# Performance work log

Hardware: AMD Instinct MI355X
Metric: run time of the kernel (lower is better)

The kernel has to match this reference:

```python
import math
import jax
import jax.numpy as jnp
from jax import lax
import numpy as np

D_MODEL = 4096
BATCH = 2
SEQ = 8192
DEPTH = 2

EPS = 1e-6
SSD_W = 2048
SSD_HEAD_DIM = 64
SSD_HEADS = SSD_W // SSD_HEAD_DIM
SSD_GROUPS = 8
SSD_STATE = 128
SSD_CONV = 4
SSD_CHUNK = 128
SSD_CONV_DIM = SSD_W + 2 * SSD_GROUPS * SSD_STATE
SWA_W = 1024
SWA_HEAD_DIM = 64
SWA_HEADS = SWA_W // SWA_HEAD_DIM
SWA_KV_HEADS = 4
WINDOW = 128
REL_BUCKETS = 32
REL_MAX_DIST = 128
GLA_W = 1024
GLA_HEADS = 4
GLA_DV = GLA_W // GLA_HEADS
GLA_DK = GLA_DV // 2
GLA_K_TOT = GLA_HEADS * GLA_DK
GLA_RANK = 16
GLA_TAU = 16.0
GLA_CHUNK = 64
D_MIX = SSD_W + SWA_W + GLA_W
D_FF = 11008
FFN_CONV = 3
SPLIT_SIZES = (SSD_W, SSD_CONV_DIM, SSD_HEADS,
               SWA_W, SWA_KV_HEADS * SWA_HEAD_DIM, SWA_KV_HEADS * SWA_HEAD_DIM,
               GLA_K_TOT, GLA_K_TOT, GLA_W, GLA_W, GLA_RANK)
D_IN = sum(SPLIT_SIZES)


def rmsnorm(x, w):
    xf = x.astype(jnp.float32)
    y = xf * lax.rsqrt(jnp.mean(xf * xf, axis=-1, keepdims=True) + EPS)
    return (y * w.astype(jnp.float32)).astype(x.dtype)


def causal_dwconv(x, w, b):
    K = w.shape[0]
    S = x.shape[1]
    xp = jnp.pad(x, ((0, 0), (K - 1, 0), (0, 0)))
    y = b
    for i in range(K):
        y = y + xp[:, i:i + S] * w[i]
    return y


def t5_bucket(dist):
    max_exact = REL_BUCKETS // 2
    d = jnp.maximum(dist.astype(jnp.float32), 1.0)
    large = max_exact + (jnp.log(d / max_exact) / math.log(REL_MAX_DIST / max_exact)
                         * (REL_BUCKETS - max_exact)).astype(jnp.int32)
    large = jnp.minimum(large, REL_BUCKETS - 1)
    return jnp.where(dist < max_exact, dist, large)


def t5_window_bias(rel_bias):
    qi = jnp.arange(WINDOW)[:, None]
    kj = jnp.arange(2 * WINDOW)[None, :]
    dist = jnp.clip(qi + WINDOW - kj, 0, WINDOW - 1)
    b = rel_bias[t5_bucket(dist)]
    b = jnp.transpose(b, (2, 0, 1))
    return b.reshape(SWA_KV_HEADS, SWA_HEADS // SWA_KV_HEADS, WINDOW, 2 * WINDOW).astype(jnp.float32)


def ssd_chunked(x, dt, A, Bm, Cm):
    b, s, h, p = x.shape
    g, n = Bm.shape[2], Bm.shape[3]
    r = h // g
    L = SSD_CHUNK
    c = s // L
    xd = (x * dt[..., None]).reshape(b, c, L, g, r, p)
    a_cs = jnp.cumsum((dt * A).reshape(b, c, L, g, r), axis=2)
    Bc = Bm.reshape(b, c, L, g, n)
    Cc = Cm.reshape(b, c, L, g, n)
    tril = jnp.tril(jnp.ones((L, L), bool))
    seg = a_cs[:, :, :, None] - a_cs[:, :, None, :]
    decay = jnp.exp(jnp.where(tril[:, :, None, None], seg, -jnp.inf))
    cb = jnp.einsum('bclgn,bcsgn->bclsg', Cc, Bc)
    y_diag = jnp.einsum('bclsgr,bcsgrp->bclgrp', cb[..., None] * decay, xd)
    decay_to_end = jnp.exp(a_cs[:, :, -1:] - a_cs)
    states = jnp.einsum('bcsgn,bcsgrp->bcgrpn', Bc, xd * decay_to_end[..., None])
    chunk_decay = jnp.exp(a_cs[:, :, -1])

    def step(hs, inp):
        st, dec = inp
        return hs * dec[..., None, None] + st, hs

    h0 = jnp.zeros((b, g, r, p, n), jnp.float32)
    _, prev = lax.scan(step, h0, (jnp.moveaxis(states, 1, 0), jnp.moveaxis(chunk_decay, 1, 0)))
    prev = jnp.moveaxis(prev, 0, 1)
    y_off = jnp.einsum('bclgn,bcgrpn->bclgrp', Cc, prev) * jnp.exp(a_cs)[..., None]
    return (y_diag + y_off).reshape(b, s, h, p)


def ssd_mixer(z, xbc, dt_raw, conv_w, conv_b, dt_bias, a_log, d_skip, norm_w):
    Bsz, S, _ = z.shape
    f32 = jnp.float32
    xbc = jax.nn.silu(causal_dwconv(xbc, conv_w, conv_b))
    xs, Bm, Cm = jnp.split(xbc, [SSD_W, SSD_W + SSD_GROUPS * SSD_STATE], axis=-1)
    xs = xs.astype(f32).reshape(Bsz, S, SSD_HEADS, SSD_HEAD_DIM)
    Bm = Bm.astype(f32).reshape(Bsz, S, SSD_GROUPS, SSD_STATE)
    Cm = Cm.astype(f32).reshape(Bsz, S, SSD_GROUPS, SSD_STATE)
    dt = jax.nn.softplus(dt_raw.astype(f32) + dt_bias.astype(f32))
    A = -jnp.exp(a_log.astype(f32))
    y = ssd_chunked(xs, dt, A, Bm, Cm) + xs * d_skip.astype(f32)[:, None]
    y = y.reshape(Bsz, S, SSD_W) * jax.nn.silu(z.astype(f32))
    yg = y.reshape(Bsz, S, SSD_GROUPS, SSD_W // SSD_GROUPS)
    yg = yg * lax.rsqrt(jnp.mean(yg * yg, axis=-1, keepdims=True) + EPS)
    return (yg.reshape(Bsz, S, SSD_W) * norm_w.astype(f32)).astype(z.dtype)


def swa_mixer(q, k, v, sinks, bias, norm_w):
    Bsz, S, _ = q.shape
    W = WINDOW
    nb = S // W
    G = SWA_HEADS // SWA_KV_HEADS
    f32 = jnp.float32
    qb = q.reshape(Bsz, nb, W, SWA_KV_HEADS, G, SWA_HEAD_DIM)
    k = k.reshape(Bsz, S, SWA_KV_HEADS, SWA_HEAD_DIM)
    v = v.reshape(Bsz, S, SWA_KV_HEADS, SWA_HEAD_DIM)

    def band(t):
        prev = jnp.pad(t, ((0, 0), (W, 0), (0, 0), (0, 0)))[:, :S]
        shp = (Bsz, nb, W, SWA_KV_HEADS, SWA_HEAD_DIM)
        return jnp.concatenate([prev.reshape(shp), t.reshape(shp)], axis=2)

    kb, vb = band(k), band(v)
    s = jnp.einsum('bnqhgd,bnkhd->bnhgqk', qb, kb).astype(f32) * (SWA_HEAD_DIM ** -0.5) + bias
    qi = jnp.arange(W)[:, None]
    kj = jnp.arange(2 * W)[None, :]
    dist = qi + W - kj
    valid = (dist >= 0) & (dist < W)
    valid_blk = jnp.where((jnp.arange(nb) == 0)[:, None, None], valid & (kj >= W), valid)
    s = jnp.where(valid_blk[None, :, None, None], s, -jnp.inf)
    sk = sinks.astype(f32).reshape(SWA_KV_HEADS, G)[None, None, :, :, None, None]
    m = jnp.maximum(jnp.max(s, axis=-1, keepdims=True), sk)
    p = jnp.exp(s - m)
    p = p / (jnp.sum(p, axis=-1, keepdims=True) + jnp.exp(sk - m))
    o = jnp.einsum('bnhgqk,bnkhd->bnqhgd', p.astype(v.dtype), vb).reshape(Bsz, S, SWA_W)
    return rmsnorm(o, norm_w)


def gla_mixer(q, k, v, g_out, g_lr, w_gate, b_gate, norm_w):
    Bsz, S, _ = q.shape
    L = GLA_CHUNK
    c = S // L
    f32 = jnp.float32
    log_a = jax.nn.log_sigmoid(g_lr.astype(f32) @ w_gate.astype(f32) + b_gate.astype(f32)) / GLA_TAU
    shp_k = (Bsz, c, L, GLA_HEADS, GLA_DK)
    q = q.astype(f32).reshape(shp_k) * (GLA_DK ** -0.5)
    k = k.astype(f32).reshape(shp_k)
    v = v.astype(f32).reshape(Bsz, c, L, GLA_HEADS, GLA_DV)
    b_cum = jnp.cumsum(log_a.reshape(shp_k), axis=2)
    q_dec = q * jnp.exp(b_cum)
    k_inv = k * jnp.exp(-b_cum)
    causal = jnp.tril(jnp.ones((L, L), bool))
    att = jnp.where(causal, jnp.einsum('bclhk,bcshk->bchls', q_dec, k_inv), 0.0)
    o = jnp.einsum('bchls,bcshv->bclhv', att, v)
    k_end = k * jnp.exp(b_cum[:, :, -1:] - b_cum)
    states = jnp.einsum('bcshk,bcshv->bchkv', k_end, v)
    decay = jnp.exp(b_cum[:, :, -1])

    def step(st_c, inp):
        st, dec = inp
        return st_c * dec[..., None] + st, st_c

    s0 = jnp.zeros((Bsz, GLA_HEADS, GLA_DK, GLA_DV), f32)
    _, prev = lax.scan(step, s0, (jnp.moveaxis(states, 1, 0), jnp.moveaxis(decay, 1, 0)))
    prev = jnp.moveaxis(prev, 0, 1)
    o = o + jnp.einsum('bclhk,bchkv->bclhv', q_dec, prev)
    o = o.reshape(Bsz, S, GLA_HEADS, GLA_DV)
    o = o * lax.rsqrt(jnp.mean(o * o, axis=-1, keepdims=True) + EPS) * norm_w.astype(f32)
    o = o.reshape(Bsz, S, GLA_W) * jax.nn.silu(g_out.astype(f32))
    return o.astype(g_out.dtype)


def setup_inputs(seed: int = 0) -> dict:
    key = jax.random.key(seed)
    ks = jax.random.split(key, 24)
    f32 = jnp.float32
    Ld = DEPTH

    def nrm(k, shape, scale):
        return jax.random.normal(k, shape, f32) * scale

    def gain(k, shape):
        return 1.0 + 0.02 * jax.random.normal(k, shape, f32)

    dt0 = jnp.exp(jax.random.uniform(ks[5], (Ld, SSD_HEADS), f32, math.log(1e-3), math.log(1e-1)))
    dt_bias = dt0 + jnp.log(-jnp.expm1(-dt0))
    a_log = jnp.log(jax.random.uniform(ks[6], (Ld, SSD_HEADS), f32, 1.0, 16.0))
    return {
        "x": nrm(ks[0], (BATCH, SEQ, D_MODEL), 1.0),
        "attn_norm": gain(ks[1], (Ld, D_MODEL)),
        "w_in": nrm(ks[2], (Ld, D_MODEL, D_IN), D_MODEL ** -0.5),
        "ssd_conv_w": nrm(ks[3], (Ld, SSD_CONV, SSD_CONV_DIM), SSD_CONV ** -0.5),
        "ssd_conv_b": nrm(ks[4], (Ld, SSD_CONV_DIM), 0.02),
        "ssd_dt_bias": dt_bias,
        "ssd_a_log": a_log,
        "ssd_d": 1.0 + 0.1 * jax.random.normal(ks[7], (Ld, SSD_HEADS), f32),
        "ssd_norm": gain(ks[8], (Ld, SSD_W)),
        "swa_sinks": nrm(ks[9], (Ld, SWA_HEADS), 1.0),
        "swa_norm": gain(ks[10], (Ld, SWA_W)),
        "gla_w_gate": nrm(ks[11], (Ld, GLA_RANK, GLA_K_TOT), GLA_RANK ** -0.5),
        "gla_b_gate": nrm(ks[12], (Ld, GLA_K_TOT), 0.5),
        "gla_norm": gain(ks[13], (Ld, GLA_DV)),
        "w_out": nrm(ks[14], (Ld, D_MIX, D_MODEL), D_MIX ** -0.5),
        "ffn_norm": gain(ks[15], (Ld, D_MODEL)),
        "w_gate": nrm(ks[16], (Ld, D_MODEL, D_FF), D_MODEL ** -0.5),
        "w_up": nrm(ks[17], (Ld, D_MODEL, D_FF), D_MODEL ** -0.5),
        "ffn_conv_w": nrm(ks[18], (Ld, FFN_CONV, D_FF), FFN_CONV ** -0.5),
        "ffn_conv_b": nrm(ks[19], (Ld, D_FF), 0.02),
        "w_down": nrm(ks[20], (Ld, D_FF, D_MODEL), D_FF ** -0.5),
        "rel_bias": nrm(ks[21], (REL_BUCKETS, SWA_HEADS), 0.5),
        "final_norm": gain(ks[22], (D_MODEL,)),
    }


def reference(x, attn_norm, w_in, ssd_conv_w, ssd_conv_b, ssd_dt_bias, ssd_a_log, ssd_d, ssd_norm,
              swa_sinks, swa_norm, gla_w_gate, gla_b_gate, gla_norm, w_out, ffn_norm, w_gate, w_up,
              ffn_conv_w, ffn_conv_b, w_down, rel_bias, final_norm):
    bias = t5_window_bias(rel_bias)
    split_at = [int(i) for i in np.cumsum(SPLIT_SIZES)[:-1]]
    for l in range(DEPTH):
        h = rmsnorm(x, attn_norm[l])
        proj = h @ w_in[l]
        (z, xbc, dt_raw, sq, sk, sv, gq, gk, gv, gg, glr) = jnp.split(proj, split_at, axis=-1)
        y_a = ssd_mixer(z, xbc, dt_raw, ssd_conv_w[l], ssd_conv_b[l], ssd_dt_bias[l],
                        ssd_a_log[l], ssd_d[l], ssd_norm[l])
        y_b = swa_mixer(sq, sk, sv, swa_sinks[l], bias, swa_norm[l])
        y_c = gla_mixer(gq, gk, gv, gg, glr, gla_w_gate[l], gla_b_gate[l], gla_norm[l])
        x = x + jnp.concatenate([y_a, y_b, y_c], axis=-1) @ w_out[l]
        h = rmsnorm(x, ffn_norm[l])
        gate = causal_dwconv(h @ w_gate[l], ffn_conv_w[l], ffn_conv_b[l])
        x = x + (jax.nn.silu(gate) * (h @ w_up[l])) @ w_down[l]
    return rmsnorm(x, final_norm)
```

## Files before the change

### kernel.hip

```cpp
#include <hip/hip_runtime.h>
#include <cstdio>
#include <cstdint>
namespace pg8 {
#define PG8_LAS __attribute__((address_space(3)))
typedef unsigned short bf16_t;
typedef short bf16x8 __attribute__((ext_vector_type(8)));
typedef float f32x4 __attribute__((ext_vector_type(4)));
typedef unsigned u32x4 __attribute__((ext_vector_type(4)));
constexpr int BM = 256, BK = 64, HALF = 128, HTB = HALF * BK * 2  , STAGE_BYTES = 8 * HTB, NXCD = 8, WGM = 8;

__host__ __device__ __forceinline__ int lds_byte(int r, int c) { const int st = (r >> 4) * 2 + (c >> 5), rr = r & 15, cc = c & 31, ob = rr * 64 + cc * 2; return st * 1024 + (ob ^ (((ob >> 9) & 1) << 5)); }
__host__ __device__ __forceinline__ void stage_rc(int b, int& R, int& C) { const int st = b / 1024, sb = b % 1024, swz = sb ^ (((sb >> 9) & 1) << 5); R = (st >> 1) * 16 + swz / 64; C = (st & 1) * 32 + (swz % 64) / 2; }
__host__ __device__ __forceinline__ int perm32(int rho) { const int n = rho >> 4, i = rho & 15; return 8 * (i >> 2) + 4 * n + (i & 3); }

struct Unit { int pm, pn; };
struct Gemm { const bf16_t* A; const bf16_t* Bt; int M, N, K; };

struct StaticOrder {
    int nM, nN, nwg, G, c;
    __host__ __device__ void init(int M, int N, int G_, int c_) { nM = M / BM; nN = N / BM; nwg = nM * nN; G = G_; c = c_; }
    __host__ __device__ bool next(int i, Unit& u) const {
        const long L = (long)i * G + c; if (L >= nwg) return false;
        int wgid = (int)L; { const int q = nwg / NXCD, r = nwg % NXCD, xcd = wgid % NXCD, off = wgid / NXCD; wgid = (xcd < r ? xcd * (q + 1) : r * (q + 1) + (xcd - r) * q) + off; }
        const int nig = WGM * nN, gid = wgid / nig, fm = gid * WGM, gsz = (nM - fm) < WGM ? (nM - fm) : WGM;
        u.pm = fm + ((wgid % nig) % gsz); u.pn = (wgid % nig) / gsz; return true;
    }
    __device__ __forceinline__ void a_ready(const Unit&) const {}
    __device__ __forceinline__ void done(const Unit&) const {}
};

__device__ __forceinline__ unsigned cvt_pk_bf16(float lo, float hi) { unsigned r; asm volatile("v_cvt_pk_bf16_f32 %0, %1, %2" : "=v"(r) : "v"(lo), "v"(hi)); return r; }

struct EpiBf16 {
    static constexpr bool PERM = true, AFTER_DRAIN = false;
    bf16_t* O; int ldc;
    __device__ __forceinline__ void operator()(const f32x4 (&acc)[2][2][4][2], const Unit& u, int wr, int wc, int fr, int fq) const {
        const int row0 = u.pm * BM + wr * 64 + fr; const int col0 = u.pn * BM + wc * 32 + 8 * fq;
#pragma unroll
        for (int ai = 0; ai < 2; ++ai)
#pragma unroll
            for (int m = 0; m < 4; ++m) { bf16_t* rowp = O + (size_t)(row0 + ai * HALF + m * 16) * ldc + col0;
#pragma unroll
                for (int bj = 0; bj < 2; ++bj) { const f32x4 v0 = acc[ai][bj][m][0], v1 = acc[ai][bj][m][1];
                    u32x4 w; w.x = cvt_pk_bf16(v0[0], v0[1]); w.y = cvt_pk_bf16(v0[2], v0[3]); w.z = cvt_pk_bf16(v1[0], v1[1]); w.w = cvt_pk_bf16(v1[2], v1[3]);
                    *(u32x4*)(rowp + bj * HALF) = w; } }
    }
};
struct EpiRes {
    static constexpr bool PERM = false, AFTER_DRAIN = false;
    const float* base; float* out; int ldc;
    __device__ __forceinline__ void operator()(const f32x4 (&acc)[2][2][4][2], const Unit& u, int wr, int wc, int fr, int fq) const {
        const int row0 = u.pm * BM + wr * 64 + fr, col0 = u.pn * BM + wc * 32 + 4 * fq;
#pragma unroll
        for (int ai = 0; ai < 2; ++ai)
#pragma unroll
            for (int m = 0; m < 4; ++m) { const size_t off = (size_t)(row0 + ai * HALF + m * 16) * ldc + col0;
#pragma unroll
                for (int bj = 0; bj < 2; ++bj)
#pragma unroll
                    for (int n = 0; n < 2; ++n) { const f32x4 bs = *(const f32x4*)(base + off + bj * HALF + n * 16); *(f32x4*)(out + off + bj * HALF + n * 16) = bs + acc[ai][bj][m][n]; } }
    }
};
template <class Epi, class Sched, bool ALIGN_EPI = false, bool SP2 = false>
__device__ __forceinline__ void gemm_phase(PG8_LAS unsigned char* lds, const Gemm g, const Sched& S, const Epi& E) {
    const int tid = threadIdx.x, wid = __builtin_amdgcn_readfirstlane(tid >> 6), lane = tid & 63, wr = wid >> 2, wc = wid & 3, fr = lane & 15, fq = lane >> 4;
    const int K = g.K, nt = K / BK;
    unsigned voffA[2], voffB[2];
#pragma unroll
    for (int i = 0; i < 2; ++i) { int R, C; stage_rc(tid * 16 + i * 8192, R, C); const int Rb = Epi::PERM ? ((R & ~31) + perm32(R & 31)) : R;
        voffA[i] = (unsigned)(R * K + C) * 2u; voffB[i] = (unsigned)(Rb * K + C) * 2u; }
    const size_t kstep = (size_t)(BK * 2);
    const size_t hstep = (size_t)HALF * K * 2;
    const size_t tstep = 2 * hstep;
    const unsigned ldsw = (unsigned)wid * 1024u;
    const int aoff = lds_byte(wr * 64 + fr, fq * 8), boff = lds_byte(wc * 32 + fr, fq * 8);
#define PG8_SA(b, h) (((b) * 2 + (h)) * HTB)
#define PG8_SB(b, h) ((4 + (b) * 2 + (h)) * HTB)
#define PG8_STAGE(bufoff, gbase, voff) do { _Pragma("unroll") for (int _i = 0; _i < 2; ++_i) \
// ... 104 lines not shown
constexpr int NWAVES = 8, NTHR = NWAVES * 64;
constexpr int BATCH = 2, SEQ = 8192, M = BATCH * SEQ, DM = 4096, DEPTH = 2;
constexpr int SSD_W = 2048, SSD_H = 32, SSD_CD = 4096;
constexpr int SWA_W = 1024, SWA_H = 16;
constexpr int GLA_W = 1024, GLA_KT = 512;
constexpr int DFF = 11008, DIN = 10800, DINP = 11008, DGU = 2 * DFF;
constexpr float EPS = 1e-6f;
constexpr int C_Z = 0, C_XBC = 2048, C_DT = 6144, C_SQ = 6176, C_SK = 7200, C_SV = 7456, C_GQ = 7712, C_GK = 8224, C_GV = 8736, C_GG = 9760, C_GLR = 10784;
enum { I_X = 0, I_ATTN_NORM, I_W_IN, I_SSD_CONV_W, I_SSD_CONV_B, I_SSD_DT_BIAS, I_SSD_A_LOG, I_SSD_D, I_SSD_NORM, I_SWA_SINKS, I_SWA_NORM, I_GLA_W_GATE, I_GLA_B_GATE, I_GLA_NORM,
       I_W_OUT, I_FFN_NORM, I_W_GATE, I_W_UP, I_FFN_CONV_W, I_FFN_CONV_B, I_W_DOWN, I_REL_BIAS, I_FINAL_NORM, N_IN };

constexpr size_t MiB = 1u << 20;
constexpr size_t WS_CTL = 0, CTL_ZERO_BYTES = 1 * MiB;
constexpr size_t WS_WIN = 1 * MiB;
constexpr size_t WS_WOUT = 87 * MiB;
constexpr size_t WS_WGU = 119 * MiB;
constexpr size_t WS_WDN = 291 * MiB;
constexpr size_t WS_H = 377 * MiB;
constexpr size_t WS_R = 505 * MiB;
constexpr size_t WS_PROJ = WS_R;
constexpr size_t WS_XBC = WS_R + 344 * MiB;
constexpr size_t WS_QD = WS_R + 472 * MiB;
constexpr size_t WS_KI = WS_R + 488 * MiB;
constexpr size_t WS_DT = WS_R + 520 * MiB;
constexpr size_t WS_ACS = WS_R + 522 * MiB;
constexpr size_t WS_DEC = WS_R + 524 * MiB;
constexpr size_t WS_GDEC = WS_R + 525 * MiB;
constexpr size_t WS_ST = WS_R + 528 * MiB;
constexpr size_t WS_PV = WS_R + 656 * MiB;
constexpr size_t WS_GST = WS_R + 720 * MiB;
constexpr size_t WS_GPV = WS_R + 848 * MiB;
constexpr size_t WS_OSWA = WS_R + 912 * MiB;
constexpr size_t WS_Y = WS_R + 976 * MiB;
constexpr size_t WS_GU = WS_R;
constexpr size_t WS_ACT = WS_R + 688 * MiB;
constexpr size_t WS_END = WS_R + 1104 * MiB;
static_assert(DEPTH == 2 && (size_t)DINP * DM * 2 == 86 * MiB && (size_t)DGU * DM * 2 == 172 * MiB && (size_t)M * DINP * 2 == 344 * MiB && (size_t)M * DGU * 2 == 688 * MiB, "ws map");
constexpr int CW_BAR = 4096;

constexpr int RING_BYTES = 131072;
constexpr int MISC_OFF = RING_BYTES + 320;
constexpr int LDS_BYTES = 147456;

#define GAS __attribute__((address_space(1)))
#define LAS __attribute__((address_space(3)))
typedef unsigned short bf16;
typedef unsigned v4u __attribute__((ext_vector_type(4)));
typedef unsigned v2u __attribute__((ext_vector_type(2)));
typedef float f32x4 __attribute__((ext_vector_type(4)));
typedef GAS unsigned gu32;
#define RLX_AGENT __ATOMIC_RELAXED, __HIP_MEMORY_SCOPE_AGENT
#define LDS_WAIT() asm volatile("s_waitcnt lgkmcnt(0)" ::: "memory")
__device__ __forceinline__ unsigned f2bf(float f) { unsigned u = __builtin_bit_cast(unsigned, f); return (u + 0x7fffu + ((u >> 16) & 1u)) >> 16; }
__device__ __forceinline__ unsigned pk2(float lo, float hi) { return f2bf(lo) | (f2bf(hi) << 16); }
__device__ __forceinline__ float bflo(unsigned w) { return __uint_as_float(w << 16); }
__device__ __forceinline__ float bfhi(unsigned w) { return __uint_as_float(w & 0xffff0000u); }
__device__ __forceinline__ float bf1(bf16 h) { return __uint_as_float((unsigned)h << 16); }
__device__ __forceinline__ float silu_f(float x) { return x / (1.f + __expf(-x)); }
__device__ __forceinline__ float wave_sum(float v) {
#pragma unroll
    for (int o = 1; o < 64; o <<= 1) v += __shfl_xor(v, o);
    return v;
}
template <int CTRL> __device__ __forceinline__ float dpp_f(float v) { return __int_as_float(__builtin_amdgcn_update_dpp(0, __float_as_int(v), CTRL, 0xf, 0xf, false)); }
__device__ __forceinline__ float row16_sum(float v) { v += dpp_f<0xB1>(v); v += dpp_f<0x4E>(v); v += dpp_f<0x124>(v); v += dpp_f<0x128>(v); return v; }
__device__ __forceinline__ float pair_sum(float v) { return v + dpp_f<0xB1>(v); }
#define XB_TMO      128
#define XB_XCNT(j)  (256  + 64 * (j))
#define XB_XSUB(j)  (1280 + 64 * (j))
#define XB_XGEN(j)  (2304 + 64 * (j))
// ... 39 lines not shown
        unsigned* bar = b.bar;
        __builtin_amdgcn_s_waitcnt(0);
        unsigned nloc = b.st[0], nx = b.st[1];
        if (nloc == 0u) { xcd_barrier_complete(bar, b.x, nloc, nx); b.st[0] = nloc; b.st[1] = nx; }
        const unsigned old = xb_add(&bar[XB_XSUB(b.x)], 1u);
        const unsigned gen = old / nloc;
        if (old + 1u == (gen + 1u) * nloc) {
            __builtin_amdgcn_fence(__ATOMIC_RELEASE, "agent");
            asm volatile("s_waitcnt vmcnt(0)" ::: "memory");
            const unsigned og = xb_add(&bar[XB_TOP], 1u);
            const unsigned tg = og / nx;
            if (og + 1u == (tg + 1u) * nx) xb_add(&bar[XB_TOPGEN], 1u);
            else XB_SPIN(xb_ld(&bar[XB_TOPGEN]) == tg, bar);
            __builtin_amdgcn_fence(__ATOMIC_ACQUIRE, "agent");
            xb_add(&bar[XB_XGEN(b.x)], 1u);
            asm volatile("s_waitcnt vmcnt(0)" ::: "memory");
        } else {
            XB_SPIN(xb_ld(&bar[XB_XGEN(b.x)]) == gen, bar);
            __builtin_amdgcn_fence(__ATOMIC_ACQUIRE, "agent");
            asm volatile("s_waitcnt vmcnt(0)" ::: "memory");
        }
    }
    __syncthreads();
}

struct Args { const float* in[N_IN]; float* out; unsigned char* ws; int ph_lo, ph_hi, li, pad; };
struct Ctx {
    LAS unsigned char* lds;
    int tid, lane, wave, G, bid;
    const float* const* in; float* out; unsigned char* ws;
};
__device__ const unsigned char T5_BUCKET[128] = {0, 1, 2, 3, 4, 5, 6, 7, 8, 9, 10, 11, 12, 13, 14, 15, 16, 16, 16, 17, 17, 18, 18, 18, 19, 19, 19, 20, 20, 20, 20, 21, 21, 21, 21, 22, 22, 22, 22, 22, 23, 23, 23, 23, 23, 23, 24, 24, 24, 24, 24, 24, 25, 25, 25, 25, 25, 25, 25, 26, 26, 26, 26, 26, 26, 26, 26, 27, 27, 27, 27, 27, 27, 27, 27, 27, 27, 28, 28, 28, 28, 28, 28, 28, 28, 28, 28, 29, 29, 29, 29, 29, 29, 29, 29, 29, 29, 29, 29, 30, 30, 30, 30, 30, 30, 30, 30, 30, 30, 30, 30, 30, 30, 31, 31, 31, 31, 31, 31, 31, 31, 31, 31, 31, 31, 31, 31, 31};

__device__ __forceinline__ void transpose_item(const float* W, int K, int N, bf16* WT, int row_off, LAS float* scr, int kb, int nb, int lane) {
    const int k0 = 64 * kb, n0 = 32 * nb; const int nn = n0 + (lane & 31); const bool nv = nn < N;
#pragma unroll 8
    for (int i = 0; i < 32; ++i) { const int kk = 2 * i + (lane >> 5); scr[kk * 33 + (lane & 31)] = nv ? W[(size_t)(k0 + kk) * N + nn] : 0.f; }
    LDS_WAIT(); asm volatile("" ::: "memory");
    const int c = lane & 7;
#pragma unroll
    for (int j = 0; j < 4; ++j) { const int n = (lane >> 3) + 8 * j; const LAS float* s = scr + (8 * c) * 33 + n;
        v4u o; o.x = pk2(s[0 * 33], s[1 * 33]); o.y = pk2(s[2 * 33], s[3 * 33]); o.z = pk2(s[4 * 33], s[5 * 33]); o.w = pk2(s[6 * 33], s[7 * 33]);
        *(GAS v4u*)(WT + (size_t)(row_off + n0 + n) * K + k0 + 8 * c) = o; }
    LDS_WAIT(); asm volatile("" ::: "memory");
}
__device__ __forceinline__ void convert_weights(Ctx& C, int l) {
    LAS float* scr = (LAS float*)(C.lds + C.wave * 16384);
    const int gw = C.bid * NWAVES + C.wave, NGW = C.G * NWAVES;
    constexpr int I_IN = 64 * 344, I_OUT = 64 * 128, I_G = 64 * 344, I_D = 172 * 128;
    constexpr int NITEMS = I_IN + I_OUT + 2 * I_G + I_D;
    const float* w_in = C.in[I_W_IN] + (size_t)l * DM * DIN; const float* w_out = C.in[I_W_OUT] + (size_t)l * DM * DM;
    const float* w_gate = C.in[I_W_GATE] + (size_t)l * DM * DFF; const float* w_up = C.in[I_W_UP] + (size_t)l * DM * DFF; const float* w_dn = C.in[I_W_DOWN] + (size_t)l * DFF * DM;
    bf16* WIN = (bf16*)(C.ws + WS_WIN); bf16* WOUT = (bf16*)(C.ws + WS_WOUT); bf16* WGU = (bf16*)(C.ws + WS_WGU); bf16* WDN = (bf16*)(C.ws + WS_WDN);
    for (int it = gw; it < NITEMS; it += NGW) {
        int r = it;
        if (r < I_IN) { transpose_item(w_in, DM, DIN, WIN, 0, scr, r / 344, r % 344, C.lane); continue; } r -= I_IN;
        if (r < I_OUT) { transpose_item(w_out, DM, DM, WOUT, 0, scr, r / 128, r % 128, C.lane); continue; } r -= I_OUT;
        if (r < I_G) { transpose_item(w_gate, DM, DFF, WGU, 0, scr, r / 344, r % 344, C.lane); continue; } r -= I_G;
        if (r < I_G) { transpose_item(w_up, DM, DFF, WGU, DFF, scr, r / 344, r % 344, C.lane); continue; } r -= I_G;
        transpose_item(w_dn, DFF, DM, WDN, 0, scr, r / 128, r % 128, C.lane);
    }
}
__device__ __forceinline__ void rmsnorm_row_bf16(const float* xrow, const float* w, bf16* orow, int lane) {
    const GAS f32x4* xr = (const GAS f32x4*)xrow + lane; const GAS f32x4* wr = (const GAS f32x4*)w + lane;
    f32x4 v[16]; float ss = 0.f;
#pragma unroll
    for (int j = 0; j < 16; ++j) { v[j] = xr[64 * j]; ss += (v[j].x * v[j].x + v[j].y * v[j].y) + (v[j].z * v[j].z + v[j].w * v[j].w); }
    const float rstd = 1.f / sqrtf(wave_sum(ss) * (1.f / DM) + EPS);
    GAS v2u* o8 = (GAS v2u*)orow + lane;
#pragma unroll
    for (int j = 0; j < 16; ++j) { const f32x4 g = wr[64 * j]; v2u o; o.x = pk2(v[j].x * rstd * g.x, v[j].y * rstd * g.y); o.y = pk2(v[j].z * rstd * g.z, v[j].w * rstd * g.w); o8[64 * j] = o; }
}
__device__ __forceinline__ void rmsnorm_phase(Ctx& C, const float* X, const float* w, bf16* H) {
    const int gw = C.bid * NWAVES + C.wave, NGW = C.G * NWAVES;
    for (int m = gw; m < M; m += NGW) rmsnorm_row_bf16(X + (size_t)m * DM, w, H + (size_t)m * DM, C.lane);
}
__device__ __forceinline__ void final_norm_phase(Ctx& C, float* X, const float* w) {
    const int gw = C.bid * NWAVES + C.wave, NGW = C.G * NWAVES;
    for (int m = gw; m < M; m += NGW) {
        GAS f32x4* xr = (GAS f32x4*)(X + (size_t)m * DM) + C.lane; const GAS f32x4* wr = (const GAS f32x4*)w + C.lane;
        f32x4 v[16]; float ss = 0.f;
#pragma unroll
        for (int j = 0; j < 16; ++j) { v[j] = xr[64 * j]; ss += (v[j].x * v[j].x + v[j].y * v[j].y) + (v[j].z * v[j].z + v[j].w * v[j].w); }
        const float rstd = 1.f / sqrtf(wave_sum(ss) * (1.f / DM) + EPS);
#pragma unroll
        for (int j = 0; j < 16; ++j) { const f32x4 g = wr[64 * j]; xr[64 * j] = v[j] * rstd * g; }
    }
}

typedef short bf16x8 __attribute__((ext_vector_type(8)));
typedef short s16x4 __attribute__((ext_vector_type(4)));
__device__ __forceinline__ f32x4 mfma16(bf16x8 a, bf16x8 b, f32x4 c) { return __builtin_amdgcn_mfma_f32_16x16x32_bf16(a, b, c, 0, 0, 0); }
__device__ __forceinline__ bf16x8 pack8(f32x4 lo, f32x4 hi) { v4u w; w.x = pg8::cvt_pk_bf16(lo.x, lo.y); w.y = pg8::cvt_pk_bf16(lo.z, lo.w); w.z = pg8::cvt_pk_bf16(hi.x, hi.y); w.w = pg8::cvt_pk_bf16(hi.z, hi.w); return __builtin_bit_cast(bf16x8, w); }
// ... 342 lines not shown
#pragma unroll
                    for (int r = 0; r < 4; ++r) { const int s = 32 * ks2 + 16 * t2 + 4 * hq + r; const float d = fminf(acs_l - acs[s * 4 + hh], 0.f);
                        lm[t2][r] = (s <= tl) ? cb[2 * ks2 + t2][r] * __expf(d) * dts[s * 4 + hh] : 0.f; }
                const bf16x8 pf = pack8(lm[0], lm[1]);
#pragma unroll
                for (int pt = 0; pt < 4; ++pt) ya[pt] = mfma16(trfrag(Ximg, XI_STRIDE, 32 * ks2 + 4 * hq, 32 * ks2 + 16 + 4 * hq, hh * 64 + 16 * pt, lane), pf, ya[pt]);
            }
        }
        const float Dh = C.in[I_SSD_D][l * SSD_H + 4 * g + hh];
#pragma unroll
        for (int pt = 0; pt < 4; ++pt) { const int col = hh * 64 + 16 * pt + 4 * hq; const v2u xw = *(const LAS v2u*)(Ximg + tl * XI_STRIDE + col * 2); const v2u zz = *(const GAS v2u*)(PROJ + row * DINP + C_Z + g * 256 + col);
            f32x4 v; v.x = (ya[pt].x + Dh * bflo(xw.x)) * silu_f(bflo(zz.x)); v.y = (ya[pt].y + Dh * bfhi(xw.x)) * silu_f(bfhi(zz.x)); v.z = (ya[pt].z + Dh * bflo(xw.y)) * silu_f(bflo(zz.y)); v.w = (ya[pt].w + Dh * bfhi(xw.y)) * silu_f(bfhi(zz.y));
            *(GAS f32x4*)(YT + col) = v; ssq += (v.x * v.x + v.y * v.y) + (v.z * v.z + v.w * v.w); }
    }
    ssq = xsum4(ssq);
    const float rstd = 1.f / sqrtf(ssq * (1.f / 256.f) + EPS);
    const float* ssd_norm = C.in[I_SSD_NORM] + (size_t)l * SSD_W + g * 256;
    asm volatile("s_waitcnt vmcnt(0)" ::: "memory");
#pragma unroll 4
    for (int i = 0; i < 16; ++i) { const int col = 16 * i + 4 * hq; const f32x4 gn = *(const GAS f32x4*)(ssd_norm + col); const f32x4 v = *(const GAS f32x4*)(YT + col);
        v2u ow; ow.x = pk2(v.x * rstd * gn.x, v.y * rstd * gn.y); ow.y = pk2(v.z * rstd * gn.z, v.w * rstd * gn.w); *(GAS v2u*)(Y + row * DM + g * 256 + col) = ow; }
}

__device__ __forceinline__ void mix_c1_phase(Ctx& C, int l) {
    for (int u = C.bid; u < N_SSD_CU; u += C.G) ssd_c1_unit(C, u);
    for (int u = C.bid; u < N_GLA_CU; u += C.G) gla_c1_unit(C, u);
    for (int u = C.bid; u < N_SWA_UNITS; u += C.G) swa_unit_mfma(C, l, u);
}
__device__ __forceinline__ void mix_c3_phase(Ctx& C, int l) {
    for (int u = C.bid; u < N_SSD_CU; u += C.G) ssd_c3_unit(C, l, u);
    for (int u = C.bid; u < N_GLA_CU; u += C.G) gla_c3_unit(C, l, u);
}

__device__ __forceinline__ void act_phase(Ctx& C, int l) {
    const bf16* GU = (const bf16*)(C.ws + WS_GU); bf16* ACT = (bf16*)(C.ws + WS_ACT);
    const float* cw = C.in[I_FFN_CONV_W] + (size_t)l * 3 * DFF; const float* cb = C.in[I_FFN_CONV_B] + (size_t)l * DFF;
    constexpr int NCG = DFF / 8, NRB = M / 32; constexpr long NIT = (long)NCG * NRB;
    for (long it = (long)C.bid * NTHR + C.tid; it < NIT; it += (long)C.G * NTHR) {
        const int cg = (int)(it % NCG), rb = (int)(it / NCG), c0 = 8 * cg, r0 = 32 * rb;
        float w0[8], w1[8], w2[8], bb[8];
#pragma unroll
        for (int e = 0; e < 8; ++e) { w0[e] = cw[c0 + e]; w1[e] = cw[DFF + c0 + e]; w2[e] = cw[2 * DFF + c0 + e]; bb[e] = cb[c0 + e]; }
        float g1[8], g2[8];
        const bool first = (r0 % SEQ) == 0;
        { v4u a = (v4u){0u, 0u, 0u, 0u}, b2 = (v4u){0u, 0u, 0u, 0u};
          if (!first) { a = *(const GAS v4u*)(GU + (size_t)(r0 - 1) * DGU + c0); b2 = *(const GAS v4u*)(GU + (size_t)(r0 - 2) * DGU + c0); }
          g1[0] = bflo(a.x); g1[1] = bfhi(a.x); g1[2] = bflo(a.y); g1[3] = bfhi(a.y); g1[4] = bflo(a.z); g1[5] = bfhi(a.z); g1[6] = bflo(a.w); g1[7] = bfhi(a.w);
          g2[0] = bflo(b2.x); g2[1] = bfhi(b2.x); g2[2] = bflo(b2.y); g2[3] = bfhi(b2.y); g2[4] = bflo(b2.z); g2[5] = bfhi(b2.z); g2[6] = bflo(b2.w); g2[7] = bfhi(b2.w); }
#pragma unroll 4
        for (int r = 0; r < 32; ++r) {
            const v4u gw_ = *(const GAS v4u*)(GU + (size_t)(r0 + r) * DGU + c0), uw = *(const GAS v4u*)(GU + (size_t)(r0 + r) * DGU + DFF + c0);
            float g0[8], u[8], o[8];
            g0[0] = bflo(gw_.x); g0[1] = bfhi(gw_.x); g0[2] = bflo(gw_.y); g0[3] = bfhi(gw_.y); g0[4] = bflo(gw_.z); g0[5] = bfhi(gw_.z); g0[6] = bflo(gw_.w); g0[7] = bfhi(gw_.w);
            u[0] = bflo(uw.x); u[1] = bfhi(uw.x); u[2] = bflo(uw.y); u[3] = bfhi(uw.y); u[4] = bflo(uw.z); u[5] = bfhi(uw.z); u[6] = bflo(uw.w); u[7] = bfhi(uw.w);
#pragma unroll
            for (int e = 0; e < 8; ++e) { const float gc = bb[e] + w0[e] * g2[e] + w1[e] * g1[e] + w2[e] * g0[e]; o[e] = silu_f(gc) * u[e]; g2[e] = g1[e]; g1[e] = g0[e]; }
            v4u ow; ow.x = pk2(o[0], o[1]); ow.y = pk2(o[2], o[3]); ow.z = pk2(o[4], o[5]); ow.w = pk2(o[6], o[7]);
            *(GAS v4u*)(ACT + (size_t)(r0 + r) * DFF + c0) = ow;
        }
    }
}

constexpr int PH_PER_LAYER = 11, PH_FINAL = DEPTH * PH_PER_LAYER, N_PHASES = PH_FINAL + 1;
#ifndef MK_ONE_LAUNCH
#define MK_ONE_LAUNCH 1
#endif
__global__ void __launch_bounds__(NTHR, 2) fwd_kernel(Args args) {
    extern __shared__ __attribute__((aligned(16))) unsigned char lds[];
    Ctx C;
    C.lds = (LAS unsigned char*)lds;
    C.tid = threadIdx.x; C.lane = C.tid & 63; C.wave = __builtin_amdgcn_readfirstlane(C.tid >> 6);
    C.G = gridDim.x; C.bid = blockIdx.x;
    C.in = args.in; C.out = args.out; C.ws = args.ws;
    volatile LAS unsigned* MISC = (volatile LAS unsigned*)(C.lds + MISC_OFF);
    for (int u = C.tid; u < (LDS_BYTES - RING_BYTES) / 4; u += NTHR) ((LAS unsigned*)(C.lds + RING_BYTES))[u] = 0u;
    __syncthreads();
    gu32* ctl = (gu32*)(args.ws + WS_CTL);
    XcdBarrier bar = xcd_barrier_post((unsigned*)(ctl + CW_BAR) + args.li * XCD_BAR_WORDS, MISC + 8);
    const int lo = args.ph_lo, hi = args.ph_hi;
#define IN(k) (lo <= (k) && (k) < hi)
#define SEAM(k) do { if (IN(k) && IN((k) + 1)) xcd_barrier(bar); } while (0)
    float* xres = args.out;
    bf16* H = (bf16*)(args.ws + WS_H);
#define LAYER_BODY(l) do { \
        const int pb = l * PH_PER_LAYER; \
        const float* xin = (l == 0) ? args.in[I_X] : (const float*)xres; \
        if (IN(pb + 0)) { convert_weights(C, l); rmsnorm_phase(C, xin, args.in[I_ATTN_NORM] + (size_t)l * DM, H); } \
        SEAM(pb + 0); \
        if (IN(pb + 1)) { \
            pg8::Gemm g{H, (const bf16*)(args.ws + WS_WIN), M, DINP, DM}; pg8::StaticOrder S; S.init(M, DINP, C.G, C.bid); \
            pg8::EpiBf16 E{(bf16*)(args.ws + WS_PROJ), DINP}; \
            pg8::gemm_phase<pg8::EpiBf16, pg8::StaticOrder, true, true>(C.lds, g, S, E); \
        } \
        SEAM(pb + 1); \
        if (IN(pb + 2)) prep_phase(C, l); \
        SEAM(pb + 2); \
        if (IN(pb + 3)) mix_c1_phase(C, l); \
        SEAM(pb + 3); \
        if (IN(pb + 4)) scan_phase(C); \
        SEAM(pb + 4); \
        if (IN(pb + 5)) mix_c3_phase(C, l); \
        SEAM(pb + 5); \
        if (IN(pb + 6)) { \
            pg8::Gemm g{(const bf16*)(args.ws + WS_Y), (const bf16*)(args.ws + WS_WOUT), M, DM, DM}; pg8::StaticOrder S; S.init(M, DM, C.G, C.bid); \
            pg8::EpiRes E{xin, xres, DM}; \
            pg8::gemm_phase<pg8::EpiRes, pg8::StaticOrder, true, true>(C.lds, g, S, E); \
        } \
        SEAM(pb + 6); \
        if (IN(pb + 7)) rmsnorm_phase(C, xres, args.in[I_FFN_NORM] + (size_t)l * DM, H); \
        SEAM(pb + 7); \
        if (IN(pb + 8)) { \
            pg8::Gemm g{H, (const bf16*)(args.ws + WS_WGU), M, DGU, DM}; pg8::StaticOrder S; S.init(M, DGU, C.G, C.bid); \
            pg8::EpiBf16 E{(bf16*)(args.ws + WS_GU), DGU}; \
            pg8::gemm_phase<pg8::EpiBf16, pg8::StaticOrder, true, true>(C.lds, g, S, E); \
        } \
        SEAM(pb + 8); \
        if (IN(pb + 9)) act_phase(C, l); \
        SEAM(pb + 9); \
        if (IN(pb + 10)) { \
            pg8::Gemm g{(const bf16*)(args.ws + WS_ACT), (const bf16*)(args.ws + WS_WDN), M, DM, DFF}; pg8::StaticOrder S; S.init(M, DM, C.G, C.bid); \
            pg8::EpiRes E{xres, xres, DM}; \
            pg8::gemm_phase<pg8::EpiRes, pg8::StaticOrder, true, true>(C.lds, g, S, E); \
        } \
        SEAM(pb + 10); \
     \
    } while (0)
    LAYER_BODY(0);
    LAYER_BODY(1);
#undef LAYER_BODY
    if (IN(PH_FINAL)) final_norm_phase(C, xres, args.in[I_FINAL_NORM]);
#undef IN
#undef SEAM
}

extern "C" void kernel_launch(void* const* d_in, const int* in_sizes, int n_in, void* d_out, int out_size, void* d_ws, size_t ws_size, hipStream_t stream) {
    static int grid = 0;
    if (grid == 0) {
        if (n_in != N_IN || out_size != M * DM || ws_size < WS_END) { fprintf(stderr, "kernel_launch: unexpected shapes (n_in %d, out %d, ws %zu < %zu)\n", n_in, out_size, ws_size, (size_t)WS_END); grid = -1; return; }
        int dev = 0, cus = 0, per_cu = 0;
        if (hipGetDevice(&dev) != hipSuccess || hipDeviceGetAttribute(&cus, hipDeviceAttributeMultiprocessorCount, dev) != hipSuccess) { grid = -1; return; }
        if (hipFuncSetAttribute((const void*)fwd_kernel, hipFuncAttributeMaxDynamicSharedMemorySize, LDS_BYTES) != hipSuccess) { fprintf(stderr, "kernel_launch: hipFuncSetAttribute failed\n"); grid = -1; return; }
        if (hipOccupancyMaxActiveBlocksPerMultiprocessor(&per_cu, (const void*)fwd_kernel, NTHR, LDS_BYTES) != hipSuccess || per_cu < 1) { fprintf(stderr, "kernel_launch: occupancy query says %d\n", per_cu); (void)hipGetLastError(); grid = -1; return; }
        grid = cus;
    }
    if (grid < 0) return;
    if (hipMemsetAsync((char*)d_ws + WS_CTL, 0, CTL_ZERO_BYTES, stream) != hipSuccess) return;
    Args a{};
    for (int i = 0; i < N_IN; ++i) a.in[i] = (const float*)d_in[i];
    a.out = (float*)d_out; a.ws = (unsigned char*)d_ws; a.pad = 0;
#if MK_ONE_LAUNCH
// ... 8 lines not shown
```

Baseline: 13.07 ms.

## Fuse FFN conv+SiLU gating into gate/up GEMM epilogue; pipeline weight conversion

Gate and up weight columns are interleaved per 256-column tile so that a single GEMM tile holds matching gate and up outputs. The epilogue then applies the causal depthwise conv3 using DPP cross-lane shifts, computes silu(gate)*up and writes the bf16 activation directly. This removes the separate full-size gate/up intermediate and its later reread. Rows at 64-row block boundaries, whose conv taps cross lanes or blocks, are saved as fp32 halo rows and recomputed in a small fixup phase. Separately, the weight transpose/convert loop is software-pipelined with double register buffers so that global loads overlap the LDS transpose. The cost is a more complex epilogue and boundary bookkeeping that must stay correct.

```diff
diff --git a/kernel.hip b/kernel.hip
--- a/kernel.hip
+++ b/kernel.hip
@@ -44,6 +44,38 @@
                 for (int bj = 0; bj < 2; ++bj) { const f32x4 v0 = acc[ai][bj][m][0], v1 = acc[ai][bj][m][1];
                     u32x4 w; w.x = cvt_pk_bf16(v0[0], v0[1]); w.y = cvt_pk_bf16(v0[2], v0[3]); w.z = cvt_pk_bf16(v1[0], v1[1]); w.w = cvt_pk_bf16(v1[2], v1[3]);
                     *(u32x4*)(rowp + bj * HALF) = w; } }
+    }
+};
+template <int CTRL> __device__ __forceinline__ float dpp_old(float old, float v) { return __int_as_float(__builtin_amdgcn_update_dpp(__float_as_int(old), __float_as_int(v), CTRL, 0xf, 0xf, false)); }
+struct EpiGateUp {
+    static constexpr bool PERM = true, AFTER_DRAIN = false;
+    bf16_t* ACT; const float* cw; const float* cb; float* HTG; float* HTU; float* HBG; int dff;
+    __device__ __forceinline__ void operator()(const f32x4 (&acc)[2][2][4][2], const Unit& u, int wr, int wc, int fr, int fq) const {
+        const int j0 = u.pn * 128 + wc * 32 + 8 * fq;
+        float w0[8], w1[8], w2[8], bb[8];
+#pragma unroll
+        for (int h = 0; h < 2; ++h) { const f32x4 a = *(const f32x4*)(cw + j0 + 4 * h), b = *(const f32x4*)(cw + dff + j0 + 4 * h), c = *(const f32x4*)(cw + 2 * dff + j0 + 4 * h), d = *(const f32x4*)(cb + j0 + 4 * h);
+#pragma unroll
+            for (int e = 0; e < 4; ++e) { w0[4 * h + e] = a[e]; w1[4 * h + e] = b[e]; w2[4 * h + e] = c[e]; bb[4 * h + e] = d[e]; } }
+#pragma unroll
+        for (int ai = 0; ai < 2; ++ai) {
+            const int rowb = u.pm * BM + ai * HALF + wr * 64; const size_t blk = (size_t)(rowb >> 6);
+#pragma unroll
+            for (int m = 0; m < 4; ++m) {
+                const int row = rowb + 16 * m + fr; float o[8];
+#pragma unroll
+                for (int n = 0; n < 2; ++n)
+#pragma unroll
+                    for (int e = 0; e < 4; ++e) { const int k = 4 * n + e; const float g0 = acc[ai][0][m][n][e], up = acc[ai][1][m][n][e]; const float gp = m > 0 ? acc[ai][0][m > 0 ? m - 1 : 0][n][e] : 0.f;
+                        const float g1 = dpp_old<0x111>(dpp_old<0x121>(0.f, gp), g0), g2 = dpp_old<0x112>(dpp_old<0x122>(0.f, gp), g0);
+                        const float gc = bb[k] + w0[k] * g2 + w1[k] * g1 + w2[k] * g0; o[k] = gc / (1.f + __expf(-gc)) * up; }
+                u32x4 w; w.x = cvt_pk_bf16(o[0], o[1]); w.y = cvt_pk_bf16(o[2], o[3]); w.z = cvt_pk_bf16(o[4], o[5]); w.w = cvt_pk_bf16(o[6], o[7]);
+                *(u32x4*)(ACT + (size_t)row * dff + j0) = w;
+                if (m == 0 && fr < 2) { float* pg = HTG + (blk * 2 + fr) * dff + j0; float* pu = HTU + (blk * 2 + fr) * dff + j0;
+                    *(f32x4*)pg = acc[ai][0][0][0]; *(f32x4*)(pg + 4) = acc[ai][0][0][1]; *(f32x4*)pu = acc[ai][1][0][0]; *(f32x4*)(pu + 4) = acc[ai][1][0][1]; }
+                if (m == 3 && fr >= 14) { float* pg = HBG + (blk * 2 + (fr - 14)) * dff + j0; *(f32x4*)pg = acc[ai][0][3][0]; *(f32x4*)(pg + 4) = acc[ai][0][3][1]; }
+            }
+        }
     }
 };
 struct EpiRes {
@@ -214,10 +246,10 @@
 constexpr size_t WS_GPV = WS_R + 848 * MiB;
 constexpr size_t WS_OSWA = WS_R + 912 * MiB;
 constexpr size_t WS_Y = WS_R + 976 * MiB;
-constexpr size_t WS_GU = WS_R;
 constexpr size_t WS_ACT = WS_R + 688 * MiB;
+constexpr size_t WS_HTG = WS_R + 1032 * MiB, WS_HTU = WS_R + 1054 * MiB, WS_HBG = WS_R + 1076 * MiB;
 constexpr size_t WS_END = WS_R + 1104 * MiB;
-static_assert(DEPTH == 2 && (size_t)DINP * DM * 2 == 86 * MiB && (size_t)DGU * DM * 2 == 172 * MiB && (size_t)M * DINP * 2 == 344 * MiB && (size_t)M * DGU * 2 == 688 * MiB, "ws map");
+static_assert(DEPTH == 2 && (size_t)DINP * DM * 2 == 86 * MiB && (size_t)DGU * DM * 2 == 172 * MiB && (size_t)M * DINP * 2 == 344 * MiB , "ws map");
 constexpr int CW_BAR = 4096;
 
 constexpr int RING_BYTES = 131072;
@@ -323,33 +355,52 @@
 };
 __device__ const unsigned char T5_BUCKET[128] = {0, 1, 2, 3, 4, 5, 6, 7, 8, 9, 10, 11, 12, 13, 14, 15, 16, 16, 16, 17, 17, 18, 18, 18, 19, 19, 19, 20, 20, 20, 20, 21, 21, 21, 21, 22, 22, 22, 22, 22, 23, 23, 23, 23, 23, 23, 24, 24, 24, 24, 24, 24, 25, 25, 25, 25, 25, 25, 25, 26, 26, 26, 26, 26, 26, 26, 26, 27, 27, 27, 27, 27, 27, 27, 27, 27, 27, 28, 28, 28, 28, 28, 28, 28, 28, 28, 28, 29, 29, 29, 29, 29, 29, 29, 29, 29, 29, 29, 29, 30, 30, 30, 30, 30, 30, 30, 30, 30, 30, 30, 30, 30, 30, 31, 31, 31, 31, 31, 31, 31, 31, 31, 31, 31, 31, 31, 31, 31};
 
-__device__ __forceinline__ void transpose_item(const float* W, int K, int N, bf16* WT, int row_off, LAS float* scr, int kb, int nb, int lane) {
-    const int k0 = 64 * kb, n0 = 32 * nb; const int nn = n0 + (lane & 31); const bool nv = nn < N;
-#pragma unroll 8
-    for (int i = 0; i < 32; ++i) { const int kk = 2 * i + (lane >> 5); scr[kk * 33 + (lane & 31)] = nv ? W[(size_t)(k0 + kk) * N + nn] : 0.f; }
+struct TItem { const float* src; bf16* dst; int N, K, nvalid; };
+__device__ __forceinline__ TItem titem_decode(Ctx& C, int l, int it) {
+    constexpr int I_IN = 64 * 344, I_OUT = 64 * 128, I_G = 64 * 344;
+    TItem t; int r = it, kb, nb;
+    if (r < I_IN) { kb = r / 344; nb = r % 344; t.N = DIN; t.K = DM; t.src = C.in[I_W_IN] + (size_t)l * DM * DIN; t.dst = (bf16*)(C.ws + WS_WIN) + (size_t)(32 * nb) * DM; }
+    else if ((r -= I_IN) < I_OUT) { kb = r / 128; nb = r % 128; t.N = DM; t.K = DM; t.src = C.in[I_W_OUT] + (size_t)l * DM * DM; t.dst = (bf16*)(C.ws + WS_WOUT) + (size_t)(32 * nb) * DM; }
+    else if ((r -= I_OUT) < I_G) { kb = r / 344; nb = r % 344; t.N = DFF; t.K = DM; t.src = C.in[I_W_GATE] + (size_t)l * DM * DFF; t.dst = (bf16*)(C.ws + WS_WGU) + (size_t)(256 * (nb >> 2) + 32 * (nb & 3)) * DM; }
+    else if ((r -= I_G) < I_G) { kb = r / 344; nb = r % 344; t.N = DFF; t.K = DM; t.src = C.in[I_W_UP] + (size_t)l * DM * DFF; t.dst = (bf16*)(C.ws + WS_WGU) + (size_t)(256 * (nb >> 2) + 128 + 32 * (nb & 3)) * DM; }
+    else { r -= I_G; kb = r / 128; nb = r % 128; t.N = DM; t.K = DFF; t.src = C.in[I_W_DOWN] + (size_t)l * DFF * DM; t.dst = (bf16*)(C.ws + WS_WDN) + (size_t)(32 * nb) * DFF; }
+    t.src += (size_t)(64 * kb) * t.N + 32 * nb; t.dst += 64 * kb;
+    const int rem = t.N - 32 * nb; t.nvalid = rem >= 32 ? 32 : (rem > 0 ? rem : 0);
+    return t;
+}
+__device__ __forceinline__ void titem_load(const TItem& t, float (&v)[32], int lane) {
+    const bool nv = (lane & 31) < t.nvalid; const float* p = t.src + (size_t)(lane >> 5) * t.N + (lane & 31);
+#pragma unroll
+    for (int i = 0; i < 32; ++i) v[i] = nv ? p[(size_t)(2 * i) * t.N] : 0.f;
+}
+__device__ __forceinline__ void titem_store(const TItem& t, const float (&v)[32], LAS float* scr, int lane) {
+#pragma unroll
+    for (int i = 0; i < 32; ++i) scr[(2 * i + (lane >> 5)) * 33 + (lane & 31)] = v[i];
     LDS_WAIT(); asm volatile("" ::: "memory");
     const int c = lane & 7;
 #pragma unroll
     for (int j = 0; j < 4; ++j) { const int n = (lane >> 3) + 8 * j; const LAS float* s = scr + (8 * c) * 33 + n;
         v4u o; o.x = pk2(s[0 * 33], s[1 * 33]); o.y = pk2(s[2 * 33], s[3 * 33]); o.z = pk2(s[4 * 33], s[5 * 33]); o.w = pk2(s[6 * 33], s[7 * 33]);
-        *(GAS v4u*)(WT + (size_t)(row_off + n0 + n) * K + k0 + 8 * c) = o; }
+        *(GAS v4u*)(t.dst + (size_t)n * t.K + 8 * c) = o; }
     LDS_WAIT(); asm volatile("" ::: "memory");
 }
 __device__ __forceinline__ void convert_weights(Ctx& C, int l) {
     LAS float* scr = (LAS float*)(C.lds + C.wave * 16384);
     const int gw = C.bid * NWAVES + C.wave, NGW = C.G * NWAVES;
-    constexpr int I_IN = 64 * 344, I_OUT = 64 * 128, I_G = 64 * 344, I_D = 172 * 128;
-    constexpr int NITEMS = I_IN + I_OUT + 2 * I_G + I_D;
-    const float* w_in = C.in[I_W_IN] + (size_t)l * DM * DIN; const float* w_out = C.in[I_W_OUT] + (size_t)l * DM * DM;
-    const float* w_gate = C.in[I_W_GATE] + (size_t)l * DM * DFF; const float* w_up = C.in[I_W_UP] + (size_t)l * DM * DFF; const float* w_dn = C.in[I_W_DOWN] + (size_t)l * DFF * DM;
-    bf16* WIN = (bf16*)(C.ws + WS_WIN); bf16* WOUT = (bf16*)(C.ws + WS_WOUT); bf16* WGU = (bf16*)(C.ws + WS_WGU); bf16* WDN = (bf16*)(C.ws + WS_WDN);
-    for (int it = gw; it < NITEMS; it += NGW) {
-        int r = it;
-        if (r < I_IN) { transpose_item(w_in, DM, DIN, WIN, 0, scr, r / 344, r % 344, C.lane); continue; } r -= I_IN;
-        if (r < I_OUT) { transpose_item(w_out, DM, DM, WOUT, 0, scr, r / 128, r % 128, C.lane); continue; } r -= I_OUT;
-        if (r < I_G) { transpose_item(w_gate, DM, DFF, WGU, 0, scr, r / 344, r % 344, C.lane); continue; } r -= I_G;
-        if (r < I_G) { transpose_item(w_up, DM, DFF, WGU, DFF, scr, r / 344, r % 344, C.lane); continue; } r -= I_G;
-        transpose_item(w_dn, DFF, DM, WDN, 0, scr, r / 128, r % 128, C.lane);
+    constexpr int NITEMS = 64 * 344 * 3 + 64 * 128 + 172 * 128;
+    int it = gw; if (it >= NITEMS) return;
+    TItem cur = titem_decode(C, l, it); float va[32], vb[32];
+    titem_load(cur, va, C.lane);
+    for (;;) {
+        int nx = it + NGW; TItem tn = cur; const bool hn = nx < NITEMS;
+        if (hn) { tn = titem_decode(C, l, nx); titem_load(tn, vb, C.lane); }
+        titem_store(cur, va, scr, C.lane);
+        if (!hn) break;
+        nx += NGW; const bool hn2 = nx < NITEMS; TItem t2 = tn;
+        if (hn2) { t2 = titem_decode(C, l, nx); titem_load(t2, va, C.lane); }
+        titem_store(tn, vb, scr, C.lane);
+        if (!hn2) break;
+        cur = t2; it = nx;
     }
 }
 __device__ __forceinline__ void rmsnorm_row_bf16(const float* xrow, const float* w, bf16* orow, int lane) {
@@ -758,32 +809,21 @@
     for (int u = C.bid; u < N_GLA_CU; u += C.G) gla_c3_unit(C, l, u);
 }
 
-__device__ __forceinline__ void act_phase(Ctx& C, int l) {
-    const bf16* GU = (const bf16*)(C.ws + WS_GU); bf16* ACT = (bf16*)(C.ws + WS_ACT);
+__device__ __forceinline__ void act_fixup_phase(Ctx& C, int l) {
+    bf16* ACT = (bf16*)(C.ws + WS_ACT); const float* HTG = (const float*)(C.ws + WS_HTG); const float* HTU = (const float*)(C.ws + WS_HTU); const float* HBG = (const float*)(C.ws + WS_HBG);
     const float* cw = C.in[I_FFN_CONV_W] + (size_t)l * 3 * DFF; const float* cb = C.in[I_FFN_CONV_B] + (size_t)l * DFF;
-    constexpr int NCG = DFF / 8, NRB = M / 32; constexpr long NIT = (long)NCG * NRB;
-    for (long it = (long)C.bid * NTHR + C.tid; it < NIT; it += (long)C.G * NTHR) {
-        const int cg = (int)(it % NCG), rb = (int)(it / NCG), c0 = 8 * cg, r0 = 32 * rb;
-        float w0[8], w1[8], w2[8], bb[8];
-#pragma unroll
-        for (int e = 0; e < 8; ++e) { w0[e] = cw[c0 + e]; w1[e] = cw[DFF + c0 + e]; w2[e] = cw[2 * DFF + c0 + e]; bb[e] = cb[c0 + e]; }
-        float g1[8], g2[8];
-        const bool first = (r0 % SEQ) == 0;
-        { v4u a = (v4u){0u, 0u, 0u, 0u}, b2 = (v4u){0u, 0u, 0u, 0u};
-          if (!first) { a = *(const GAS v4u*)(GU + (size_t)(r0 - 1) * DGU + c0); b2 = *(const GAS v4u*)(GU + (size_t)(r0 - 2) * DGU + c0); }
-          g1[0] = bflo(a.x); g1[1] = bfhi(a.x); g1[2] = bflo(a.y); g1[3] = bfhi(a.y); g1[4] = bflo(a.z); g1[5] = bfhi(a.z); g1[6] = bflo(a.w); g1[7] = bfhi(a.w);
-          g2[0] = bflo(b2.x); g2[1] = bfhi(b2.x); g2[2] = bflo(b2.y); g2[3] = bfhi(b2.y); g2[4] = bflo(b2.z); g2[5] = bfhi(b2.z); g2[6] = bflo(b2.w); g2[7] = bfhi(b2.w); }
-#pragma unroll 4
-        for (int r = 0; r < 32; ++r) {
-            const v4u gw_ = *(const GAS v4u*)(GU + (size_t)(r0 + r) * DGU + c0), uw = *(const GAS v4u*)(GU + (size_t)(r0 + r) * DGU + DFF + c0);
-            float g0[8], u[8], o[8];
-            g0[0] = bflo(gw_.x); g0[1] = bfhi(gw_.x); g0[2] = bflo(gw_.y); g0[3] = bfhi(gw_.y); g0[4] = bflo(gw_.z); g0[5] = bfhi(gw_.z); g0[6] = bflo(gw_.w); g0[7] = bfhi(gw_.w);
-            u[0] = bflo(uw.x); u[1] = bfhi(uw.x); u[2] = bflo(uw.y); u[3] = bfhi(uw.y); u[4] = bflo(uw.z); u[5] = bfhi(uw.z); u[6] = bflo(uw.w); u[7] = bfhi(uw.w);
-#pragma unroll
-            for (int e = 0; e < 8; ++e) { const float gc = bb[e] + w0[e] * g2[e] + w1[e] * g1[e] + w2[e] * g0[e]; o[e] = silu_f(gc) * u[e]; g2[e] = g1[e]; g1[e] = g0[e]; }
-            v4u ow; ow.x = pk2(o[0], o[1]); ow.y = pk2(o[2], o[3]); ow.z = pk2(o[4], o[5]); ow.w = pk2(o[6], o[7]);
-            *(GAS v4u*)(ACT + (size_t)(r0 + r) * DFF + c0) = ow;
-        }
+    constexpr int NC4 = DFF / 4, NIT = (M / 64) * 2 * NC4;
+    for (int it = C.bid * NTHR + C.tid; it < NIT; it += C.G * NTHR) {
+        const int c4 = it % NC4, ri = it / NC4, i = ri & 1, blk = ri >> 1, c0 = 4 * c4; const bool first = (blk % (SEQ / 64)) == 0;
+        const f32x4 z4 = (f32x4){0.f, 0.f, 0.f, 0.f};
+        const f32x4 g0 = *(const GAS f32x4*)(HTG + ((size_t)blk * 2 + i) * DFF + c0), up = *(const GAS f32x4*)(HTU + ((size_t)blk * 2 + i) * DFF + c0);
+        const f32x4 pb1 = first ? z4 : *(const GAS f32x4*)(HBG + ((size_t)(blk - 1) * 2 + 1) * DFF + c0), pb0 = first ? z4 : *(const GAS f32x4*)(HBG + ((size_t)(blk - 1) * 2 + 0) * DFF + c0);
+        const f32x4 g1 = i ? *(const GAS f32x4*)(HTG + ((size_t)blk * 2 + 0) * DFF + c0) : pb1, g2 = i ? pb1 : pb0;
+        const f32x4 w0 = *(const GAS f32x4*)(cw + c0), w1 = *(const GAS f32x4*)(cw + DFF + c0), w2 = *(const GAS f32x4*)(cw + 2 * DFF + c0), bb = *(const GAS f32x4*)(cb + c0);
+        f32x4 o;
+#pragma unroll
+        for (int e = 0; e < 4; ++e) { const float gc = bb[e] + w0[e] * g2[e] + w1[e] * g1[e] + w2[e] * g0[e]; o[e] = silu_f(gc) * up[e]; }
+        v2u ow; ow.x = pk2(o.x, o.y); ow.y = pk2(o.z, o.w); *(GAS v2u*)(ACT + (size_t)(64 * blk + i) * DFF + c0) = ow;
     }
 }
 
@@ -837,11 +877,11 @@
         SEAM(pb + 7); \
         if (IN(pb + 8)) { \
             pg8::Gemm g{H, (const bf16*)(args.ws + WS_WGU), M, DGU, DM}; pg8::StaticOrder S; S.init(M, DGU, C.G, C.bid); \
-            pg8::EpiBf16 E{(bf16*)(args.ws + WS_GU), DGU}; \
-            pg8::gemm_phase<pg8::EpiBf16, pg8::StaticOrder, true, true>(C.lds, g, S, E); \
+            pg8::EpiGateUp E{(bf16*)(args.ws + WS_ACT), args.in[I_FFN_CONV_W] + (size_t)l * 3 * DFF, args.in[I_FFN_CONV_B] + (size_t)l * DFF, (float*)(args.ws + WS_HTG), (float*)(args.ws + WS_HTU), (float*)(args.ws + WS_HBG), DFF}; \
+            pg8::gemm_phase<pg8::EpiGateUp, pg8::StaticOrder, true, true>(C.lds, g, S, E); \
         } \
         SEAM(pb + 8); \
-        if (IN(pb + 9)) act_phase(C, l); \
+        if (IN(pb + 9)) act_fixup_phase(C, l); \
         SEAM(pb + 9); \
         if (IN(pb + 10)) { \
             pg8::Gemm g{(const bf16*)(args.ws + WS_ACT), (const bf16*)(args.ws + WS_WDN), M, DM, DFF}; pg8::StaticOrder S; S.init(M, DM, C.G, C.bid); \
```

Result: faster. 12.64 ms (-3.3%).
